# Optimization experiments

Measured on AMD Instinct MI355X. Metric: run time of the kernel, lower is better.

The kernel has to match this reference:

```python
import jax, jax.numpy as jnp
from jax import lax


D_MODEL = 1024
BATCH = 16
SEQ = 2048
DEPTH = 4
DEC_BATCH = 8
DEC_SEQ = 2048

HEAD_DIM = 64
HGRN_WIDTH = (3 * D_MODEL) // 8
HGRN_HEADS = HGRN_WIDTH // HEAD_DIM
RWKV_WIDTH = (3 * D_MODEL) // 8
RWKV_HEADS = RWKV_WIDTH // HEAD_DIM
CONV_WIDTH = D_MODEL - HGRN_WIDTH - RWKV_WIDTH
DECAY_LORA = 32
ICLR_LORA = 32
GATE_LORA = 64
CONV_KERNEL = 31
CONV_PAD = (CONV_KERNEL - 1) // 2
FFN_HIDDEN = 4 * D_MODEL
CHUNK = 32
LN_EPS = 1e-5
RMS_EPS = 1e-6
GN_EPS = 64e-5
DN_ALPHA = (2 * DEPTH) ** 0.25
DN_BETA = (8 * DEPTH) ** -0.25

N_HGRN_COLS = 5 * HGRN_WIDTH
N_RWKV_COLS = 3 * RWKV_WIDTH + 2 * DECAY_LORA + 2 * ICLR_LORA + GATE_LORA
N_CONV_COLS = 2 * CONV_WIDTH
N_IN = N_HGRN_COLS + N_RWKV_COLS + N_CONV_COLS
IN_SPLITS = (N_HGRN_COLS, N_HGRN_COLS + N_RWKV_COLS)
RWKV_SPLITS = (RWKV_WIDTH, 2 * RWKV_WIDTH, 3 * RWKV_WIDTH,
               3 * RWKV_WIDTH + 2 * DECAY_LORA,
               3 * RWKV_WIDTH + 2 * DECAY_LORA + 2 * ICLR_LORA)


def _layer_norm(x, g, b, eps=LN_EPS):
    xf = x.astype(jnp.float32)
    mu = jnp.mean(xf, -1, keepdims=True)
    var = jnp.mean(jnp.square(xf - mu), -1, keepdims=True)
    return ((xf - mu) * lax.rsqrt(var + eps) * g.astype(jnp.float32) + b.astype(jnp.float32)).astype(x.dtype)


def _fwd_bwd(t2):
    return jnp.stack([t2[0], jnp.flip(t2[1], axis=1)])


def _hgrn2_chunkwise(q, log_f, k, v):
    *lead, L, K = q.shape
    V = v.shape[-1]
    n = L // CHUNK
    def blk(t):
        return t.reshape(*lead, n, CHUNK, t.shape[-1])
    q, log_f, k, v = blk(q), blk(log_f), blk(k), blk(v)
    lam = jnp.cumsum(log_f, axis=-2)
    lam_end = lam[..., -1:, :]
    q_dec = q * jnp.exp(lam)
    k_inv = k * jnp.exp(-lam)
    k_end = k * jnp.exp(lam_end - lam)
    upto_t = jnp.tril(jnp.ones((CHUNK, CHUNK), dtype=bool))
    scores = jnp.where(upto_t, jnp.einsum('...tk,...sk->...ts', q_dec, k_inv), 0.0)
    o_intra = jnp.einsum('...ts,...sv->...tv', scores, v)
    d_state = jnp.einsum('...sk,...sv->...kv', k_end, v)
    block_decay = jnp.exp(lam_end[..., 0, :])

    def step(S, inp):
        dec, dS = inp
        return dec[..., None] * S + dS, S

    s0 = jnp.zeros((*lead, K, V), jnp.float32)
    _, s_in = lax.scan(step, s0, (jnp.moveaxis(block_decay, -2, 0), jnp.moveaxis(d_state, -3, 0)))
    s_in = jnp.moveaxis(s_in, 0, -3)
    o_inter = jnp.einsum('...tk,...kv->...tv', q_dec, s_in)
    return (o_intra + o_inter).reshape(*lead, L, V)


def _hgrn2_mixer(cols, lb, norm_g):
    B, L, _ = cols.shape
    q, f_fw, f_bw, inp, g = jnp.split(cols.astype(jnp.float32), 5, axis=-1)
    lb = lb.astype(jnp.float32)[:, None, None, :]
    f = lb + (1.0 - lb) * jax.nn.sigmoid(jnp.stack([f_fw, f_bw]))

    def heads(t2):
        t2 = _fwd_bwd(t2)
        return t2.reshape(2, B, L, HGRN_HEADS, HEAD_DIM).transpose(0, 1, 3, 2, 4)

    o = _hgrn2_chunkwise(heads(jnp.stack([q, q])), heads(jnp.log(f)), heads(1.0 - f),
                         heads(jnp.stack([inp, inp])))
    o = o[0] + jnp.flip(o[1], axis=2)
    o = o.transpose(0, 2, 1, 3)
    o = o * lax.rsqrt(jnp.mean(jnp.square(o), -1, keepdims=True) + RMS_EPS) \
        * norm_g.astype(jnp.float32).reshape(HGRN_HEADS, HEAD_DIM)
    return o.reshape(B, L, HGRN_WIDTH) * jax.nn.silu(g)


def _rwkv7_step(S, inp):
    r, decay, k, v, kk, a = inp
    sa = jnp.einsum('dbhvk,dbhk->dbhv', S, -kk)
    S = S * decay[..., None, :] + sa[..., None] * (kk * a)[..., None, :] + v[..., None] * k[..., None, :]
    o = jnp.einsum('dbhvk,dbhk->dbhv', S, r)
    return S, o


def _rwkv7_mixer(cols, shift_mu, w0, w_up, a0, a_up, g_up, k_k, k_a, r_k, gn_g, gn_b):
    B, L, _ = cols.shape
    H, K, W = RWKV_HEADS, HEAD_DIM, RWKV_WIDTH
    u = cols.astype(jnp.float32)
    u_prev = jnp.pad(u[:, :-1], ((0, 0), (1, 0), (0, 0)))
    u_next = jnp.pad(u[:, 1:], ((0, 0), (0, 1), (0, 0)))
    u = u + shift_mu[0] * (u_prev - u) + shift_mu[1] * (u_next - u)
    r, k, v, wd, ad, gd = jnp.split(u, list(RWKV_SPLITS), axis=-1)
    wd = jnp.tanh(wd).reshape(B, L, 2, DECAY_LORA)
    ad = ad.reshape(B, L, 2, ICLR_LORA)
    w = -jax.nn.softplus(-(w0[:, None, None, :] + jnp.einsum('bldr,drc->dblc', wd, w_up))) - 0.5
    decay = jnp.exp(-jnp.exp(w.astype(jnp.float32)))
    a = jax.nn.sigmoid((a0[:, None, None, :] + jnp.einsum('bldr,drc->dblc', ad, a_up)).astype(jnp.float32))
    g = jnp.einsum('blr,rc->blc', jax.nn.sigmoid(gd), g_up).astype(jnp.float32)
    kk = (k * k_k).reshape(B, L, H, K)
    kk = (kk / jnp.maximum(jnp.linalg.norm(kk, axis=-1, keepdims=True), 1e-12)).reshape(B, L, W)
    k_dir = (k * (1.0 + (a - 1.0) * k_a)).astype(jnp.float32)

    def seq(t2):
        t2 = _fwd_bwd(t2.astype(jnp.float32))
        return jnp.moveaxis(t2.reshape(2, B, L, H, K), 2, 0)

    def shared(t):
        return seq(jnp.stack([t, t]))

    s0 = jnp.zeros((2, B, H, K, K), jnp.float32)
    _, o = lax.scan(_rwkv7_step, s0, (shared(r), seq(decay), seq(k_dir), shared(v), shared(kk), seq(a)))
    o = jnp.moveaxis(o, 0, 2)
    o = o[0] + jnp.flip(o[1], axis=1)
    mu_o = jnp.mean(o, -1, keepdims=True)
    var_o = jnp.mean(jnp.square(o - mu_o), -1, keepdims=True)
    o = (o - mu_o) * lax.rsqrt(var_o + GN_EPS) * gn_g.reshape(H, K) + gn_b.reshape(H, K)
    rh = r.reshape(B, L, H, K)
    kh = (0.5 * (k_dir[0] + k_dir[1])).reshape(B, L, H, K)
    vh = v.reshape(B, L, H, K)
    bonus = jnp.sum(rh * kh * r_k, -1, keepdims=True) * vh
    return ((o + bonus).reshape(B, L, W) * g).astype(jnp.float32)


def _conv_mixer(cols, conv_w, conv_b, ln_g, ln_b):
    val, gate = jnp.split(cols, 2, axis=-1)
    z = val * jax.nn.sigmoid(gate)
    z = lax.conv_general_dilated(z, conv_w[:, None, :], window_strides=(1,),
                                 padding=[(CONV_PAD, CONV_PAD)],
                                 dimension_numbers=('NWC', 'WIO', 'NWC'),
                                 feature_group_count=CONV_WIDTH) + conv_b
    return jax.nn.silu(_layer_norm(z, ln_g, ln_b))


def _encode(x, ln_in_g, ln_in_b, hgrn_lb_logits, w_in, hgrn_norm_g, rwkv_shift_mu, rwkv_w0,
            rwkv_w_up, rwkv_a0, rwkv_a_up, rwkv_g_up, rwkv_k_k, rwkv_k_a, rwkv_r_k, rwkv_gn_g,
            rwkv_gn_b, conv_w, conv_b, conv_ln_g, conv_ln_b, w_out, ln1_g, ln1_b, w_ffn_up,
            w_ffn_down, ln2_g, ln2_b):
    x = _layer_norm(x, ln_in_g, ln_in_b)
    lb_all = jnp.cumsum(jax.nn.softmax(hgrn_lb_logits.astype(jnp.float32), axis=1), axis=1)[:, :DEPTH]
    for l in range(DEPTH):
        proj = jnp.einsum('bld,dn->bln', x, w_in[l])
        h_cols, r_cols, c_cols = jnp.split(proj, list(IN_SPLITS), axis=-1)
        y_h = _hgrn2_mixer(h_cols, lb_all[:, l], hgrn_norm_g[l]).astype(x.dtype)
        y_r = _rwkv7_mixer(r_cols, rwkv_shift_mu[l], rwkv_w0[l], rwkv_w_up[l], rwkv_a0[l],
                           rwkv_a_up[l], rwkv_g_up[l], rwkv_k_k[l], rwkv_k_a[l], rwkv_r_k[l],
                           rwkv_gn_g[l], rwkv_gn_b[l]).astype(x.dtype)
        y_c = _conv_mixer(c_cols, conv_w[l], conv_b[l], conv_ln_g[l], conv_ln_b[l]).astype(x.dtype)
        mix = jnp.concatenate([y_h, y_r, y_c], axis=-1)
        x = _layer_norm(DN_ALPHA * x + jnp.einsum('bld,de->ble', mix, w_out[l]), ln1_g[l], ln1_b[l])
        hid = jnp.square(jax.nn.relu(jnp.einsum('bld,df->blf', x, w_ffn_up[l])))
        x = _layer_norm(DN_ALPHA * x + jnp.einsum('blf,fd->bld', hid, w_ffn_down[l]), ln2_g[l], ln2_b[l])
    return x


def setup_inputs(seed: int = 0) -> dict:
    key = jax.random.key(seed)
    ks = jax.random.split(key, 32)
    f32 = jnp.float32
    D, W, R, C = D_MODEL, HGRN_WIDTH, RWKV_WIDTH, CONV_WIDTH

    def nrm(k, shape, scale):
        return scale * jax.random.normal(k, shape, f32)

    return {
        'x_prompt': nrm(ks[0], (BATCH, SEQ, D), 1.0),
        'x_sample': nrm(ks[1], (DEC_BATCH, DEC_SEQ, D), 1.0),
        'ln_in_g': 1.0 + nrm(ks[2], (D,), 0.02),
        'ln_in_b': nrm(ks[3], (D,), 0.02),
        'hgrn_lb_logits': nrm(ks[4], (2, DEPTH + 1, W), 0.1),
        'w_in': nrm(ks[5], (DEPTH, D, N_IN), D ** -0.5),
        'hgrn_norm_g': 1.0 + nrm(ks[6], (DEPTH, W), 0.02),
        'rwkv_shift_mu': jax.random.uniform(ks[7], (DEPTH, 2, N_RWKV_COLS), f32, 0.0, 0.5),
        'rwkv_w0': jax.random.uniform(ks[8], (DEPTH, 2, R), f32, -3.0, 1.0),
        'rwkv_w_up': nrm(ks[9], (DEPTH, 2, DECAY_LORA, R), 0.1 * DECAY_LORA ** -0.5),
        'rwkv_a0': nrm(ks[10], (DEPTH, 2, R), 0.5),
        'rwkv_a_up': nrm(ks[11], (DEPTH, 2, ICLR_LORA, R), 0.1 * ICLR_LORA ** -0.5),
        'rwkv_g_up': nrm(ks[12], (DEPTH, GATE_LORA, R), GATE_LORA ** -0.5),
        'rwkv_k_k': 0.85 + nrm(ks[13], (DEPTH, R), 0.05),
        'rwkv_k_a': 1.0 + nrm(ks[14], (DEPTH, R), 0.05),
        'rwkv_r_k': nrm(ks[15], (DEPTH, RWKV_HEADS, HEAD_DIM), 0.1),
        'rwkv_gn_g': 1.0 + nrm(ks[16], (DEPTH, R), 0.02),
        'rwkv_gn_b': nrm(ks[17], (DEPTH, R), 0.02),
        'conv_w': nrm(ks[18], (DEPTH, CONV_KERNEL, C), CONV_KERNEL ** -0.5),
        'conv_b': nrm(ks[19], (DEPTH, C), 0.02),
        'conv_ln_g': 1.0 + nrm(ks[20], (DEPTH, C), 0.02),
        'conv_ln_b': nrm(ks[21], (DEPTH, C), 0.02),
        'w_out': nrm(ks[22], (DEPTH, D, D), DN_BETA * D ** -0.5),
        'ln1_g': 1.0 + nrm(ks[23], (DEPTH, D), 0.02),
        'ln1_b': nrm(ks[24], (DEPTH, D), 0.02),
        'w_ffn_up': nrm(ks[25], (DEPTH, D, FFN_HIDDEN), DN_BETA * D ** -0.5),
        'w_ffn_down': nrm(ks[26], (DEPTH, FFN_HIDDEN, D), DN_BETA * FFN_HIDDEN ** -0.5),
        'ln2_g': 1.0 + nrm(ks[27], (DEPTH, D), 0.02),
        'ln2_b': nrm(ks[28], (DEPTH, D), 0.02),
    }


def reference(x_prompt, x_sample, ln_in_g, ln_in_b, hgrn_lb_logits, w_in, hgrn_norm_g, rwkv_shift_mu,
              rwkv_w0, rwkv_w_up, rwkv_a0, rwkv_a_up, rwkv_g_up, rwkv_k_k, rwkv_k_a, rwkv_r_k,
              rwkv_gn_g, rwkv_gn_b, conv_w, conv_b, conv_ln_g, conv_ln_b, w_out, ln1_g, ln1_b,
# ... rest of the reference not shown
```

## Files before the change

kernel.hip:

```cpp
#include <hip/hip_runtime.h>
#include <hip/hip_cooperative_groups.h>
#include <cstdio>
#include <cstdint>
namespace cg = cooperative_groups;

#define LAS __attribute__((address_space(3)))
typedef unsigned short bf16_t;
typedef short bf16x8 __attribute__((ext_vector_type(8)));
typedef float f32x4 __attribute__((ext_vector_type(4)));
typedef unsigned u32x4 __attribute__((ext_vector_type(4)));
typedef unsigned u32x2 __attribute__((ext_vector_type(2)));

constexpr int D = 1024, SEQL = 2048, NSEQ = 24, MROWS = NSEQ * SEQL, DEPTH = 4, FFN = 4096;
constexpr int NIN = 3776, NINP = 3840, PS = 4096;
constexpr int RW = 384, NRW = 1344;
constexpr int P_YC = 0, P_Q = 256, P_I = 640, P_FF = 1024, P_FB = 1408, P_G = 1792;
constexpr int P_RW = 2176, P_R = P_RW, P_K = P_RW + 384, P_V = P_RW + 768, P_WD = P_RW + 1152, P_AD = P_RW + 1216, P_GD = P_RW + 1280;
constexpr int P_CV = 3520, P_CG = 3776;
constexpr float LN_EPS = 1e-5f, RMS_EPS = 1e-6f, GN_EPS = 64e-5f;
constexpr float DN_ALPHA = 1.681792830507429f;

constexpr size_t OFF_WIN = 0, SZ_WIN = (size_t)NINP * D * 2;
constexpr size_t OFF_WOUT = OFF_WIN + SZ_WIN, SZ_WOUT = (size_t)D * D * 2;
constexpr size_t OFF_WUP = OFF_WOUT + SZ_WOUT, SZ_WUP = (size_t)FFN * D * 2;
// ... 174 lines not shown
#define PG8_SA(b, h) (((b) * 2 + (h)) * HTB)
#define PG8_SB(b, h) ((4 + (b) * 2 + (h)) * HTB)
#define PG8_STAGE(bufoff, gbase, voff) do { _Pragma("unroll") for (int _i = 0; _i < 2; ++_i) \
        __builtin_amdgcn_global_load_lds((const unsigned*)((const char*)(gbase) + (voff)[_i]), (LAS unsigned*)(lds + (bufoff) + ldsw + _i * 8192), 16, 0, 0); } while (0)
#define PG8_LDA(dst, b, h) do { _Pragma("unroll") for (int m = 0; m < 4; ++m) _Pragma("unroll") for (int k = 0; k < 2; ++k) dst[m][k] = *(const LAS bf16x8*)(lds + PG8_SA(b, h) + aoff + m * 2048 + k * 1024); } while (0)
#define PG8_LDB(dst, b, h) do { _Pragma("unroll") for (int n = 0; n < 2; ++n) _Pragma("unroll") for (int k = 0; k < 2; ++k) dst[n][k] = *(const LAS bf16x8*)(lds + PG8_SB(b, h) + boff + n * 2048 + k * 1024); } while (0)
#define PG8_MMA(ai, bj, At, Bt) do { __builtin_amdgcn_s_setprio(1); _Pragma("unroll") for (int m = 0; m < 4; ++m) _Pragma("unroll") for (int n = 0; n < 2; ++n) _Pragma("unroll") for (int k = 0; k < 2; ++k) \
        acc[ai][bj][m][n] = __builtin_amdgcn_mfma_f32_16x16x32_bf16(Bt[n][k], At[m][k], acc[ai][bj][m][n], 0, 0, 0); __builtin_amdgcn_s_setprio(0); } while (0)
#define PG8_WAIT_V(n) asm volatile("s_waitcnt vmcnt(" #n ")" ::: "memory")
#define PG8_WAIT_L(n) asm volatile("s_waitcnt lgkmcnt(" #n ")" ::: "memory")
#define PG8_BAR __builtin_amdgcn_s_barrier()
#define PG8_SCHED __builtin_amdgcn_sched_barrier(0)
    Unit cur, nxt; int ui = 0;
    if (!S.next(0, cur)) return;
    f32x4 acc[2][2][4][2];
#pragma unroll
    for (int a = 0; a < 2; ++a)
#pragma unroll
        for (int b = 0; b < 2; ++b)
#pragma unroll
            for (int m = 0; m < 4; ++m)
#pragma unroll
                for (int n = 0; n < 2; ++n) acc[a][b][m][n] = (f32x4){0.f, 0.f, 0.f, 0.f};
    bf16x8 At[4][2], B0[2][2], B1[2][2];
    const char* cA = (const char*)g.A + (size_t)cur.pm * tstepA; const char* cB = (const char*)g.Bt + (size_t)cur.pn * tstepB;
    PG8_STAGE(PG8_SB(0, 0), cB, voffB); PG8_STAGE(PG8_SA(0, 0), cA, voffA); PG8_STAGE(PG8_SB(0, 1), cB + hstepB, voffB); PG8_STAGE(PG8_SA(0, 1), cA + hstepA, voffA);
    if (wr == 1) PG8_BAR;
    PG8_WAIT_V(4); PG8_BAR;
    PG8_STAGE(PG8_SB(1, 0), cB + kstep, voffB); PG8_STAGE(PG8_SA(1, 0), cA + kstep, voffA); PG8_STAGE(PG8_SB(1, 1), cB + hstepB + kstep, voffB);
    PG8_WAIT_V(6); PG8_BAR;
    for (;;) {
        const bool has_next = S.next(ui + 1, nxt);
        const char* nA = has_next ? (const char*)g.A + (size_t)nxt.pm * tstepA : cA; const char* nB = has_next ? (const char*)g.Bt + (size_t)nxt.pn * tstepB : cB;
        for (int t = 0; t < nt; t += 2) {
            const bool last = (t == nt - 2);
            const char* a1 = cA + (size_t)(t + 1) * kstep;
            const char* a2 = last ? nA : cA + (size_t)(t + 2) * kstep; const char* b2 = last ? nB : cB + (size_t)(t + 2) * kstep;
            const char* a3 = a2 + kstep; const char* b3 = b2 + kstep;
            PG8_LDB(B0, 0, 0); PG8_SCHED; PG8_LDA(At, 0, 0); PG8_STAGE(PG8_SA(1, 1), a1 + hstepA, voffA);
            PG8_WAIT_L(8); PG8_BAR; PG8_WAIT_L(0); PG8_MMA(0, 0, At, B0); PG8_BAR; PG8_SCHED;
            PG8_LDB(B1, 0, 1); PG8_STAGE(PG8_SB(0, 0), b2, voffB);
            PG8_BAR; PG8_WAIT_L(0); PG8_MMA(0, 1, At, B1); PG8_BAR;
            PG8_LDA(At, 0, 1); PG8_STAGE(PG8_SA(0, 0), a2, voffA);
            PG8_BAR; PG8_WAIT_L(0); PG8_MMA(1, 0, At, B0); PG8_BAR; PG8_SCHED;
            PG8_STAGE(PG8_SB(0, 1), b2 + hstepB, voffB);
            PG8_WAIT_V(6); PG8_BAR; PG8_MMA(1, 1, At, B1); PG8_BAR;
            PG8_LDB(B0, 1, 0); PG8_SCHED; PG8_LDA(At, 1, 0); PG8_STAGE(PG8_SA(0, 1), a2 + hstepA, voffA);
            PG8_WAIT_L(8); PG8_BAR; PG8_WAIT_L(0); PG8_MMA(0, 0, At, B0); PG8_BAR; PG8_SCHED;
            PG8_LDB(B1, 1, 1); PG8_STAGE(PG8_SB(1, 0), b3, voffB);
            PG8_BAR; PG8_WAIT_L(0); PG8_MMA(0, 1, At, B1); PG8_BAR;
            PG8_LDA(At, 1, 1); PG8_STAGE(PG8_SA(1, 0), a3, voffA);
            PG8_BAR; PG8_WAIT_L(0); PG8_MMA(1, 0, At, B0); PG8_BAR; PG8_SCHED;
            PG8_STAGE(PG8_SB(1, 1), b3 + hstepB, voffB);
            PG8_WAIT_V(6); PG8_BAR; PG8_MMA(1, 1, At, B1); PG8_BAR;
        }
        E(acc, cur, wr, wc, fr, fq);
        if (!has_next) break;
#pragma unroll
        for (int a = 0; a < 2; ++a)
#pragma unroll
            for (int b = 0; b < 2; ++b)
#pragma unroll
                for (int m = 0; m < 4; ++m)
#pragma unroll
                    for (int n = 0; n < 2; ++n) acc[a][b][m][n] = (f32x4){0.f, 0.f, 0.f, 0.f};
        cur = nxt; cA = nA; cB = nB; ++ui;
    }
    PG8_WAIT_V(0);
    if (wr == 0) PG8_BAR;
    PG8_BAR;
#undef PG8_SA
#undef PG8_SB
#undef PG8_STAGE
#undef PG8_LDA
#undef PG8_LDB
#undef PG8_MMA
#undef PG8_WAIT_V
#undef PG8_WAIT_L
#undef PG8_BAR
#undef PG8_SCHED
}
}

__device__ __forceinline__ void transpose_item(const float* W, int Nsrc, int ksrc0, int nsrc0, bf16_t* WT, int K, int k0, int n0, LAS float* scr, int lane) {
#pragma unroll 8
    for (int i = 0; i < 32; ++i) { const int kk = 2 * i + (lane >> 5);
        scr[kk * 33 + (lane & 31)] = nsrc0 >= 0 ? W[(size_t)(ksrc0 + kk) * Nsrc + nsrc0 + (lane & 31)] : 0.f; }
    asm volatile("s_waitcnt lgkmcnt(0)" ::: "memory");
    const int c = lane & 7;
#pragma unroll
    for (int j = 0; j < 4; ++j) { const int n = (lane >> 3) + 8 * j; const LAS float* s = scr + (8 * c) * 33 + n;
        u32x4 o; o.x = pk2(s[0 * 33], s[1 * 33]); o.y = pk2(s[2 * 33], s[3 * 33]); o.z = pk2(s[4 * 33], s[5 * 33]); o.w = pk2(s[6 * 33], s[7 * 33]);
        *(u32x4*)(WT + (size_t)(n0 + n) * K + k0 + 8 * c) = o; }
    asm volatile("s_waitcnt lgkmcnt(0)" ::: "memory");
}
__device__ __forceinline__ int win_colmap(int n0) {
    if (n0 < 384) return n0;
    if (n0 < 768) return 1152 + (n0 - 384);
    if (n0 < 1152) return 384 + (n0 - 768);
    if (n0 < 1536) return 768 + (n0 - 1152);
    if (n0 < NIN) return n0;
    return -1;
}
__device__ __forceinline__ void convert_weights(const Params& p, int l, LAS unsigned char* lds, int widx, int nw) {
    const int tid_ = opaque_tid(); const int wave = tid_ >> 6, lane = tid_ & 63;
    LAS float* scr = (LAS float*)(lds + wave * 8448);
    bf16_t* win_t = (bf16_t*)(p.ws + OFF_WIN); bf16_t* wout_t = (bf16_t*)(p.ws + OFF_WOUT); bf16_t* wup_t = (bf16_t*)(p.ws + OFF_WUP); bf16_t* wdn_t = (bf16_t*)(p.ws + OFF_WDN);
    const float* w_in = p.in[5] + (size_t)l * D * NIN; const float* w_out = p.in[22] + (size_t)l * D * D;
    const float* w_up = p.in[25] + (size_t)l * D * FFN; const float* w_dn = p.in[26] + (size_t)l * FFN * D;
    constexpr int I_IN = (D / 64) * (NINP / 32), I_OUT = (D / 64) * (D / 32), I_UP = (D / 64) * (FFN / 32), I_DN = (FFN / 64) * (D / 32);
    for (int it = widx; it < I_IN + I_OUT + I_UP + I_DN; it += nw) {
        int r = it;
        if (r < I_IN) { const int nb = NINP / 32, kb = r / nb, n0 = (r % nb) * 32; transpose_item(w_in, NIN, kb * 64, win_colmap(n0), win_t, D, kb * 64, n0, scr, lane); continue; } r -= I_IN;
        if (r < I_OUT) { const int nb = D / 32, kb = r / nb, n0 = (r % nb) * 32, k0 = kb * 64; const int ks = k0 < 256 ? 768 + k0 : k0 - 256;
            transpose_item(w_out, D, ks, n0, wout_t, D, k0, n0, scr, lane); continue; } r -= I_OUT;
        if (r < I_UP) { const int nb = FFN / 32, kb = r / nb, n0 = (r % nb) * 32; transpose_item(w_up, FFN, kb * 64, n0, wup_t, D, kb * 64, n0, scr, lane); continue; } r -= I_UP;
        { const int nb = D / 32, kb = r / nb, n0 = (r % nb) * 32; transpose_item(w_dn, D, kb * 64, n0, wdn_t, FFN, kb * 64, n0, scr, lane); }
    }
}

__device__ __forceinline__ void ln_row(const float* src, float* dst32, bf16_t* dstb, const float* g, const float* b, int lane_) {
    int lane = lane_; asm volatile("" : "+v"(lane));
    const f32x4* xr = (const f32x4*)src + lane;
    f32x4 v[4]; float s = 0.f;
#pragma unroll
    for (int j = 0; j < 4; ++j) { v[j] = xr[64 * j]; s += (v[j].x + v[j].y) + (v[j].z + v[j].w); }
    const float mean = wave_sum(s) * (1.f / D); float s2 = 0.f;
#pragma unroll
    for (int j = 0; j < 4; ++j) { v[j] = v[j] - mean; s2 += (v[j].x * v[j].x + v[j].y * v[j].y) + (v[j].z * v[j].z + v[j].w * v[j].w); }
    const float rstd = rsqrtf(wave_sum(s2) * (1.f / D) + LN_EPS);
#pragma unroll
    for (int j = 0; j < 4; ++j) {
        const f32x4 gg = ((const f32x4*)g)[lane + 64 * j], bb = ((const f32x4*)b)[lane + 64 * j];
        f32x4 o = v[j] * rstd * gg + bb;
        ((f32x4*)dst32)[lane + 64 * j] = o;
        u32x2 w; w.x = pk2(o.x, o.y); w.y = pk2(o.z, o.w);
        ((u32x2*)dstb)[lane + 64 * j] = w;
    }
}

#define DSR128(dst, addr, off) asm volatile("ds_read_b128 %0, %1 offset:%2" : "=v"(dst) : "v"(addr), "n"(off))
#define DSR32(dst, addr, off) asm volatile("ds_read_b32 %0, %1 offset:%2" : "=v"(dst) : "v"(addr), "n"(off))
#define LGKM0() do { asm volatile("s_waitcnt lgkmcnt(0)" ::: "memory"); __builtin_amdgcn_sched_barrier(0); } while (0)
#define SCHEDB __builtin_amdgcn_sched_barrier(0)
__device__ __forceinline__ float xsum32(float x) { auto r = __builtin_amdgcn_permlane32_swap(__float_as_uint(x), __float_as_uint(x), false, false); return __uint_as_float(r[0]) + __uint_as_float(r[1]); }
__device__ __forceinline__ float xsum16(float x) { auto r = __builtin_amdgcn_permlane16_swap(__float_as_uint(x), __float_as_uint(x), false, false); return __uint_as_float(r[0]) + __uint_as_float(r[1]); }

constexpr int RTC = 32;
#define RW_ISSUE(BUF, bk, bv, vvn) do { \
    DSR128(BUF[0], bk, 0); DSR128(BUF[1], bk, 16); DSR128(BUF[2], bk, 32); DSR128(BUF[3], bk, 48); \
    DSR128(BUF[4], bk, 256); DSR128(BUF[5], bk, 272); DSR128(BUF[6], bk, 288); DSR128(BUF[7], bk, 304); \
    DSR128(BUF[8], bk, 512); DSR128(BUF[9], bk, 528); DSR128(BUF[10], bk, 544); DSR128(BUF[11], bk, 560); \
    DSR128(BUF[12], bk, 768); DSR128(BUF[13], bk, 784); DSR128(BUF[14], bk, 800); DSR128(BUF[15], bk, 816); \
    DSR128(BUF[16], bk, 1024); DSR128(BUF[17], bk, 1040); DSR128(BUF[18], bk, 1056); DSR128(BUF[19], bk, 1072); \
    DSR32(vvn, bv, 1280); } while (0)
#define RW_COMPUTE(BUF) do { \
    f32x4 sacc = S4[0] * BUF[0] + S4[1] * BUF[1]; sacc += S4[2] * BUF[2] + S4[3] * BUF[3]; \
    const float sa = -xsum16(xsum32((sacc.x + sacc.y) + (sacc.z + sacc.w))); \
    f32x4 oacc = (f32x4){0.f, 0.f, 0.f, 0.f}; \
    _Pragma("unroll") for (int i_ = 0; i_ < 4; ++i_) { f32x4 sv = S4[i_] * BUF[4 + i_] + (sa * BUF[8 + i_] + vv * BUF[12 + i_]); S4[i_] = sv; oacc += sv * BUF[16 + i_]; } \
    oval = xsum16(xsum32((oacc.x + oacc.y) + (oacc.z + oacc.w))); } while (0)

__device__ __forceinline__ void rwkv_scan_wg(const Params& p, int l, int pairIdx, LAS unsigned char* lds) {
    const int tid = opaque_tid(), wave = tid >> 6, lane = tid & 63;
    const int b = pairIdx / 6, h = pairIdx % 6;
    LAS float* ring = (LAS float*)lds;
    const int dir = wave >> 2, rq = wave & 3;
    const int c = h * 64 + lane;
    const bf16_t* proj = (const bf16_t*)(p.ws + OFF_PROJ);
    bf16_t* o_r = (bf16_t*)(p.ws + OFF_T);
    constexpr int NCH = SEQL / RTC;
    const int kp = lane >> 4, row = lane & 15, v0 = rq * 16 + row;
    f32x4 S4[4];
#pragma unroll
    for (int k = 0; k < 4; ++k) S4[k] = (f32x4){0.f, 0.f, 0.f, 0.f};
    f32x4 A[20], B[20]; float vv = 0.f, vvn = 0.f, oval = 0.f;
    const unsigned ring_addr = (unsigned)(unsigned long long)ring + (unsigned)(dir * RTC * 1536);
    const unsigned offk = ring_addr + kp * 64, offv = ring_addr + v0 * 4;
    bf16_t* orow = o_r + ((size_t)dir * MROWS + (size_t)b * SEQL) * RW + h * 64 + v0;
    const float w0c = p.in[8][(l * 2 + dir) * RW + c], a0c = p.in[10][(l * 2 + dir) * RW + c];
    const float kkc = p.in[13][l * RW + c], kac = p.in[14][l * RW + c];
    const float* mu0 = p.in[7] + (size_t)(l * 2 + 0) * NRW; const float* mu1 = mu0 + NRW;
    const float mr0 = mu0[c], mr1 = mu1[c], mk0 = mu0[384 + c], mk1 = mu1[384 + c], mv0 = mu0[768 + c], mv1 = mu1[768 + c];
    const int lcol = lane < 32 ? 1152 + dir * 32 + lane : 1216 + dir * 32 + (lane - 32);
    const float ml0 = mu0[lcol], ml1 = mu1[lcol];
    for (int chunk = 0; chunk < NCH; ++chunk) {
        {
            const int s0 = chunk * RTC + rq * 8;
            const int tlo = dir ? SEQL - 8 - s0 : s0;
            float rr[10], rk_[10], rv[10], rl[10];
#pragma unroll
            for (int q = 0; q < 10; ++q) {
                const int tr = tlo - 1 + q; const bool ok = (tr >= 0) && (tr < SEQL);
                const bf16_t* pr = proj + ((size_t)b * SEQL + (ok ? tr : 0)) * PS; const float m = ok ? 1.f : 0.f;
                rr[q] = m * bf2f(pr[P_R + c]); rk_[q] = m * bf2f(pr[P_K + c]); rv[q] = m * bf2f(pr[P_V + c]); rl[q] = m * bf2f(pr[P_RW + lcol]);
            }
            float rs[8], ks[8], vs[8], lo[8];
#pragma unroll
            for (int i = 0; i < 8; ++i) {
                const float rc = dir ? rr[8 - i] : rr[i + 1], rp = dir ? rr[7 - i] : rr[i], rn = dir ? rr[9 - i] : rr[i + 2];
                const float kc = dir ? rk_[8 - i] : rk_[i + 1], kp_ = dir ? rk_[7 - i] : rk_[i], kn = dir ? rk_[9 - i] : rk_[i + 2];
                const float vc = dir ? rv[8 - i] : rv[i + 1], vp = dir ? rv[7 - i] : rv[i], vn = dir ? rv[9 - i] : rv[i + 2];
                const float lc = dir ? rl[8 - i] : rl[i + 1], lp = dir ? rl[7 - i] : rl[i], ln = dir ? rl[9 - i] : rl[i + 2];
                rs[i] = rc + mr0 * (rp - rc) + mr1 * (rn - rc);
                ks[i] = kc + mk0 * (kp_ - kc) + mk1 * (kn - kc);
                vs[i] = vc + mv0 * (vp - vc) + mv1 * (vn - vc);
                lo[i] = lc + ml0 * (lp - lc) + ml1 * (ln - lc);
            }
            int zoff = 0; asm volatile("" : "+s"(zoff));
            float wup[32], aup[32];
            { const float* wu = p.in[9] + (size_t)((l * 2 + dir) * 32) * RW + c + zoff; const float* au = p.in[11] + (size_t)((l * 2 + dir) * 32) * RW + c + zoff;
#pragma unroll
              for (int r = 0; r < 32; ++r) { wup[r] = wu[(size_t)r * RW]; aup[r] = au[(size_t)r * RW]; } }
#pragma unroll
            for (int i = 0; i < 8; ++i) {
                const int sl = rq * 8 + i;
                const float e2 = __expf(2.f * lo[i]); const float th = 1.f - 2.f / (e2 + 1.f);
                const float x = lane < 32 ? th : lo[i];
                float wacc0 = w0c, wacc1 = 0.f, aacc0 = a0c, aacc1 = 0.f;
#pragma unroll
                for (int r = 0; r < 32; r += 2) {
                    wacc0 += rdlane(x, r) * wup[r]; wacc1 += rdlane(x, r + 1) * wup[r + 1];
                    aacc0 += rdlane(x, 32 + r) * aup[r]; aacc1 += rdlane(x, 33 + r) * aup[r + 1]; }
                const float wpre = wacc0 + wacc1, apre = aacc0 + aacc1;
                const float w = -__logf(1.f + __expf(-wpre)) - 0.5f;
                const float dec = __expf(-__expf(w));
                const float a = sigmoidf_(apre);
                float kk = ks[i] * kkc; const float n2 = wave_sum(kk * kk); kk = kk / fmaxf(sqrtf(n2), 1e-12f);
                const float kd = ks[i] * (1.f + (a - 1.f) * kac);
                LAS float* o = ring + (size_t)((dir * RTC + sl) * 6) * 64;
                o[0 * 64 + lane] = kk; o[1 * 64 + lane] = dec; o[2 * 64 + lane] = kk * a; o[3 * 64 + lane] = kd; o[4 * 64 + lane] = rs[i]; o[5 * 64 + lane] = vs[i];
            }
        }
        __syncthreads();
        {
            RW_ISSUE(A, offk, offv, vvn);
#pragma unroll 1
            for (int sl = 0; sl < RTC; sl += 2) {
                const unsigned bk1 = offk + (sl + 1) * 1536, bv1 = offv + (sl + 1) * 1536, bk2 = bk1 + 1536, bv2 = bv1 + 1536;
                const int s = chunk * RTC + sl;
                LGKM0(); vv = vvn; RW_ISSUE(B, bk1, bv1, vvn); SCHEDB; RW_COMPUTE(A); SCHEDB;
                if (kp == 0) { const int t = dir ? SEQL - 1 - s : s; orow[(size_t)t * RW] = (bf16_t)f2bf(oval); }
                LGKM0(); vv = vvn; RW_ISSUE(A, bk2, bv2, vvn); SCHEDB; RW_COMPUTE(B); SCHEDB;
                if (kp == 0) { const int t = dir ? SEQL - 2 - s : s + 1; orow[(size_t)t * RW] = (bf16_t)f2bf(oval); }
            }
            LGKM0();
        }
        __syncthreads();
    }
}

constexpr int TC = 16;
#define HG_ISSUE(BUF, bk, Q) do { \
    DSR128(BUF[0], bk, Q); DSR128(BUF[1], bk, Q + 16); DSR128(BUF[2], bk, Q + 32); DSR128(BUF[3], bk, Q + 48); \
    DSR128(BUF[4], bk, 256 + Q); DSR128(BUF[5], bk, 256 + Q + 16); DSR128(BUF[6], bk, 256 + Q + 32); DSR128(BUF[7], bk, 256 + Q + 48); \
    DSR128(BUF[8], bk, 512 + Q); DSR128(BUF[9], bk, 512 + Q + 16); DSR128(BUF[10], bk, 512 + Q + 32); DSR128(BUF[11], bk, 512 + Q + 48); } while (0)
#define HG_HALF(BUF, J) do { _Pragma("unroll") for (int i_ = 0; i_ < 4; ++i_) { \
    f32x4 sv = S4[4 * (J) + i_] * BUF[i_] + BUF[4 + i_] * iv; S4[4 * (J) + i_] = sv; oacc += sv * BUF[8 + i_]; } } while (0)

__device__ __forceinline__ void hgrn_scan_wg(const Params& p, int l, int grp, LAS unsigned char* lds) {
    const int tid = opaque_tid(), wave = tid >> 6, lane = tid & 63;
    constexpr int HTC = 16, NCH = SEQL / HTC;
    LAS float* ring = (LAS float*)lds;
    LAS float* lbt = (LAS float*)(lds + 4 * HTC * 4 * 64 * 4);
    bf16_t* proj = (bf16_t*)(p.ws + OFF_PROJ);
    for (int i = tid; i < 2 * RW; i += 512) { const int dr = i / RW, cc = i % RW; const float* lg = p.in[4] + (size_t)dr * 5 * RW + cc;
        float e[5], mx = -1e30f;
#pragma unroll
        for (int j = 0; j < 5; ++j) { e[j] = lg[j * RW]; mx = fmaxf(mx, e[j]); }
        float sum = 0.f, cum = 0.f;
#pragma unroll
        for (int j = 0; j < 5; ++j) { e[j] = __expf(e[j] - mx); sum += e[j]; if (j <= l) cum += e[j]; }
        lbt[i] = cum / sum; }
    __syncthreads();
    const int j = wave >> 1, half = wave & 1, kp = lane >> 5, col = half * 32 + (lane & 31);
    const int cch = grp * 4 + j;
    const int cdir = cch & 1, cb = (cch >> 1) / 6, chh = (cch >> 1) % 6;
    bf16_t* orow = proj + (size_t)cb * SEQL * PS + (cdir ? P_FB : P_FF) + chh * 64 + col;
    const bf16_t* prow = proj + (size_t)cb * SEQL * PS + chh * 64 + lane;
    const float lb = lbt[cdir * RW + chh * 64 + lane];
    f32x4 S4[8];
#pragma unroll
    for (int k = 0; k < 8; ++k) S4[k] = (f32x4){0.f, 0.f, 0.f, 0.f};
    f32x4 A[12], B[12], oacc = (f32x4){0.f, 0.f, 0.f, 0.f}; float iv = 0.f, ivn = 0.f;
    const unsigned ring_addr = (unsigned)(unsigned long long)ring;
    const unsigned cbase = ring_addr + (unsigned)((j * HTC) * 1024);
    const unsigned offk = cbase + kp * 128, offv = cbase + col * 4;
    for (int chunk = 0; chunk < NCH; ++chunk) {
        {
            float qv[8], fv[8], ivv[8];
#pragma unroll
            for (int i = 0; i < 8; ++i) {
                const int sl = half * 8 + i, s = chunk * HTC + sl, t = cdir ? SEQL - 1 - s : s;
                const bf16_t* pr = prow + (size_t)t * PS;
                qv[i] = bf2f(pr[P_Q]); fv[i] = bf2f(pr[cdir ? P_FB : P_FF]); ivv[i] = bf2f(pr[P_I]);
            }
#pragma unroll
            for (int i = 0; i < 8; ++i) {
                const int sl = half * 8 + i;
                const float f = lb + (1.f - lb) * sigmoidf_(fv[i]);
                LAS float* o = ring + (size_t)((j * HTC + sl) * 4) * 64;
                o[lane] = f; o[64 + lane] = 1.f - f; o[128 + lane] = qv[i]; o[192 + lane] = ivv[i];
            }
        }
        __syncthreads();
        {
            HG_ISSUE(A, offk, 0); DSR32(ivn, offv, 768);
#pragma unroll 1
            for (int sl = 0; sl < HTC; ++sl) {
                const unsigned bk = offk + sl * 1024, nbk = bk + 1024, nbv = offv + (sl + 1) * 1024;
                LGKM0(); iv = ivn; HG_ISSUE(B, bk, 64); SCHEDB; oacc = (f32x4){0.f, 0.f, 0.f, 0.f}; HG_HALF(A, 0); SCHEDB;
                LGKM0(); HG_ISSUE(A, nbk, 0); DSR32(ivn, nbv, 768); SCHEDB; HG_HALF(B, 1); SCHEDB;
                const float oval = xsum32((oacc.x + oacc.y) + (oacc.z + oacc.w));
                const int s = chunk * HTC + sl, t = cdir ? SEQL - 1 - s : s;
                if (kp == 0) orow[(size_t)t * PS] = (bf16_t)f2bf(oval);
            }
            LGKM0();
        }
        __syncthreads();
    }
}

__device__ __forceinline__ void conv_wg(const Params& p, int l, int first, int stride, LAS unsigned char* lds) {
    const int tid = opaque_tid(), wave = tid >> 6, lane = tid & 63;
    LAS float* z = (LAS float*)lds;
    LAS float* ot = (LAS float*)(lds + 62 * 256 * 4);
    bf16_t* proj = (bf16_t*)(p.ws + OFF_PROJ);
    const int ch = tid & 255, half = tid >> 8;
    float w[31];
#pragma unroll
    for (int j = 0; j < 31; ++j) w[j] = p.in[18][(size_t)(l * 31 + j) * 256 + ch];
    const float cb = p.in[19][l * 256 + ch];
    const f32x4 lg = ((const f32x4*)(p.in[20] + l * 256))[lane], lbv = ((const f32x4*)(p.in[21] + l * 256))[lane];
    for (int tile = first; tile < MROWS / 32; tile += stride) {
        const int row0 = tile * 32, b = row0 / SEQL, t0 = row0 % SEQL;
        for (int r = half; r < 62; r += 2) { const int t = t0 - 15 + r; float zz = 0.f;
            if (t >= 0 && t < SEQL) { const bf16_t* pr = proj + ((size_t)b * SEQL + t) * PS; zz = bf2f(pr[P_CV + ch]) * sigmoidf_(bf2f(pr[P_CG + ch])); }
            z[r * 256 + ch] = zz; }
        __syncthreads();
#pragma unroll 4
        for (int tt = 0; tt < 16; ++tt) { const int tok = half * 16 + tt; float acc = cb;
#pragma unroll
            for (int j = 0; j < 31; ++j) acc += w[j] * z[(tok + j) * 256 + ch];
            ot[tok * 256 + ch] = acc; }
        __syncthreads();
#pragma unroll
        for (int q = 0; q < 4; ++q) { const int tok = wave * 4 + q;
            f32x4 v = *(const LAS f32x4*)(ot + tok * 256 + lane * 4);
            const float mean = wave_sum((v.x + v.y) + (v.z + v.w)) * (1.f / 256.f);
            v = v - mean;
            const float var = wave_sum((v.x * v.x + v.y * v.y) + (v.z * v.z + v.w * v.w)) * (1.f / 256.f);
            const float rstd = rsqrtf(var + LN_EPS);
            f32x4 y = v * rstd * lg + lbv;
            y.x = y.x * sigmoidf_(y.x); y.y = y.y * sigmoidf_(y.y); y.z = y.z * sigmoidf_(y.z); y.w = y.w * sigmoidf_(y.w);
            u32x2 wv; wv.x = pk2(y.x, y.y); wv.y = pk2(y.z, y.w);
            *(u32x2*)(proj + (size_t)(row0 + tok) * PS + P_YC + lane * 4) = wv; }
        __syncthreads();
    }
}

__device__ __forceinline__ void combine_phase(const Params& p, int l, int widx, int nw, LAS unsigned char* lds) {
    const int tid = opaque_tid(), lane = tid & 63;
    bf16_t* proj = (bf16_t*)(p.ws + OFF_PROJ);
    const bf16_t* o_r = (const bf16_t*)(p.ws + OFF_T);
    LAS unsigned* WA = (LAS unsigned*)lds;
    LAS unsigned* WG = (LAS unsigned*)(lds + 49152);
    {
        const float* aup = p.in[11] + (size_t)(l * 2 * 32) * RW; const float* gup = p.in[12] + (size_t)(l * 64) * RW;
        for (int i = tid; i < 2 * 32 * 3 * 64; i += 512) { const int ln = i & 63, hp = (i >> 6) % 3, dr = i / 192; const float* s = aup + (size_t)dr * RW + (2 * hp) * 64 + ln; WA[i] = pk2(s[0], s[64]); }
        for (int i = tid; i < 64 * 3 * 64; i += 512) { const int ln = i & 63, hp = (i >> 6) % 3, r = i / 192; const float* s = gup + (size_t)r * RW + (2 * hp) * 64 + ln; WG[i] = pk2(s[0], s[64]); }
    }
    __syncthreads();
    const float* mu0 = p.in[7] + (size_t)(l * 2 + 0) * NRW; const float* mu1 = mu0 + NRW;
    const float mad0 = mu0[1216 + lane], mad1 = mu1[1216 + lane], mgd0 = mu0[1280 + lane], mgd1 = mu1[1280 + lane];
    for (int g4 = widx; g4 < MROWS / 2; g4 += nw) {
        const int row0 = g4 * 2;
        float adv[2], sgv[2];
#pragma unroll
        for (int tt = 0; tt < 2; ++tt) { const int row = row0 + tt, t = row % SEQL; const bf16_t* pr = proj + (size_t)row * PS;
            const bool hp = t > 0, hn = t < SEQL - 1; const bf16_t* pp = hp ? pr - PS : pr; const bf16_t* pn = hn ? pr + PS : pr; const float fp = hp ? 1.f : 0.f, fn = hn ? 1.f : 0.f;
            const float ac = bf2f(pr[P_AD + lane]), ap = fp * bf2f(pp[P_AD + lane]), an = fn * bf2f(pn[P_AD + lane]);
            const float gc = bf2f(pr[P_GD + lane]), gp = fp * bf2f(pp[P_GD + lane]), gn = fn * bf2f(pn[P_GD + lane]);
            adv[tt] = ac + mad0 * (ap - ac) + mad1 * (an - ac);
            sgv[tt] = sigmoidf_(gc + mgd0 * (gp - gc) + mgd1 * (gn - gc)); }
        float A0[2][6], A1[2][6], G[2][6];
#pragma unroll
        for (int tt = 0; tt < 2; ++tt)
#pragma unroll
            for (int h = 0; h < 6; ++h) { A0[tt][h] = 0.f; A1[tt][h] = 0.f; G[tt][h] = 0.f; }
#pragma unroll 4
        for (int r = 0; r < 32; ++r) {
            float w0[6], w1[6];
#pragma unroll
            for (int hp = 0; hp < 3; ++hp) { const unsigned u0 = WA[(r * 3 + hp) * 64 + lane], u1 = WA[((32 + r) * 3 + hp) * 64 + lane];
                w0[2 * hp] = __uint_as_float(u0 << 16); w0[2 * hp + 1] = __uint_as_float(u0 & 0xffff0000u); w1[2 * hp] = __uint_as_float(u1 << 16); w1[2 * hp + 1] = __uint_as_float(u1 & 0xffff0000u); }
#pragma unroll
            for (int tt = 0; tt < 2; ++tt) { const float s0 = rdlane(adv[tt], r), s1 = rdlane(adv[tt], 32 + r);
// ... 135 lines not shown
```

Measured before the change: 14.77 ms.

## Factor RWKV decay into cumulative scaling and compute LoRA with MFMA

The per-step diagonal decay multiply in the RWKV scan is removed. Keys, queries and removal vectors are pre-scaled by the cumulative decay (exp of the running log-decay sum) within 8-step sub-chunks, and the state is rescaled once per sub-chunk. This cuts the per-step LDS reads from 20 to 16 vectors and drops one multiply per state element. The 32-rank decay/iclr LoRA projections now use bf16 MFMA instructions through LDS staging instead of lane-broadcast FMAs. The costs are lower LoRA precision (bf16) and a risk of overflow or underflow from exp of the cumulative decay inside each sub-chunk.

```diff
diff --git a/kernel.hip b/kernel.hip
--- a/kernel.hip
+++ b/kernel.hip
@@ -350,19 +350,19 @@
     DSR128(BUF[4], bk, 256); DSR128(BUF[5], bk, 272); DSR128(BUF[6], bk, 288); DSR128(BUF[7], bk, 304); \
     DSR128(BUF[8], bk, 512); DSR128(BUF[9], bk, 528); DSR128(BUF[10], bk, 544); DSR128(BUF[11], bk, 560); \
     DSR128(BUF[12], bk, 768); DSR128(BUF[13], bk, 784); DSR128(BUF[14], bk, 800); DSR128(BUF[15], bk, 816); \
-    DSR128(BUF[16], bk, 1024); DSR128(BUF[17], bk, 1040); DSR128(BUF[18], bk, 1056); DSR128(BUF[19], bk, 1072); \
-    DSR32(vvn, bv, 1280); } while (0)
+    DSR32(vvn, bv, 1024); } while (0)
 #define RW_COMPUTE(BUF) do { \
     f32x4 sacc = S4[0] * BUF[0] + S4[1] * BUF[1]; sacc += S4[2] * BUF[2] + S4[3] * BUF[3]; \
-    const float sa = -xsum16(xsum32((sacc.x + sacc.y) + (sacc.z + sacc.w))); \
+    const float sa = xsum16(xsum32((sacc.x + sacc.y) + (sacc.z + sacc.w))); \
     f32x4 oacc = (f32x4){0.f, 0.f, 0.f, 0.f}; \
-    _Pragma("unroll") for (int i_ = 0; i_ < 4; ++i_) { f32x4 sv = S4[i_] * BUF[4 + i_] + (sa * BUF[8 + i_] + vv * BUF[12 + i_]); S4[i_] = sv; oacc += sv * BUF[16 + i_]; } \
+    _Pragma("unroll") for (int i_ = 0; i_ < 4; ++i_) { f32x4 sv = S4[i_] + (sa * BUF[4 + i_] + vv * BUF[8 + i_]); S4[i_] = sv; oacc += sv * BUF[12 + i_]; } \
     oval = xsum16(xsum32((oacc.x + oacc.y) + (oacc.z + oacc.w))); } while (0)
 
 __device__ __forceinline__ void rwkv_scan_wg(const Params& p, int l, int pairIdx, LAS unsigned char* lds) {
     const int tid = opaque_tid(), wave = tid >> 6, lane = tid & 63;
     const int b = pairIdx / 6, h = pairIdx % 6;
     LAS float* ring = (LAS float*)lds;
+    LAS float* lam = (LAS float*)(lds + 81920);
     const int dir = wave >> 2, rq = wave & 3;
     const int c = h * 64 + lane;
     const bf16_t* proj = (const bf16_t*)(p.ws + OFF_PROJ);
@@ -372,8 +372,9 @@
     f32x4 S4[4];
 #pragma unroll
     for (int k = 0; k < 4; ++k) S4[k] = (f32x4){0.f, 0.f, 0.f, 0.f};
-    f32x4 A[20], B[20]; float vv = 0.f, vvn = 0.f, oval = 0.f;
-    const unsigned ring_addr = (unsigned)(unsigned long long)ring + (unsigned)(dir * RTC * 1536);
+    f32x4 A[16], B[16]; float vv = 0.f, vvn = 0.f, oval = 0.f;
+    const unsigned ring_addr = (unsigned)(unsigned long long)ring + (unsigned)(dir * RTC * 1280);
+    const unsigned lam_addr = (unsigned)(unsigned long long)lam + (unsigned)(dir * 4 * 256) + kp * 64;
     const unsigned offk = ring_addr + kp * 64, offv = ring_addr + v0 * 4;
     bf16_t* orow = o_r + ((size_t)dir * MROWS + (size_t)b * SEQL) * RW + h * 64 + v0;
     const float w0c = p.in[8][(l * 2 + dir) * RW + c], a0c = p.in[10][(l * 2 + dir) * RW + c];
@@ -382,6 +383,13 @@
     const float mr0 = mu0[c], mr1 = mu1[c], mk0 = mu0[384 + c], mk1 = mu1[384 + c], mv0 = mu0[768 + c], mv1 = mu1[768 + c];
     const int lcol = lane < 32 ? 1152 + dir * 32 + lane : 1216 + dir * 32 + (lane - 32);
     const float ml0 = mu0[lcol], ml1 = mu1[lcol];
+    bf16x8 Bw[4], Ba[4];
+    {   const float* wu = p.in[9] + (size_t)((l * 2 + dir) * 32) * RW + h * 64 + (lane & 15); const float* au = p.in[11] + (size_t)((l * 2 + dir) * 32) * RW + h * 64 + (lane & 15);
+#pragma unroll
+        for (int ct = 0; ct < 4; ++ct)
+#pragma unroll
+            for (int jj = 0; jj < 8; ++jj) { const int r = (lane >> 4) * 8 + jj;
+                Bw[ct][jj] = (short)f2bf(wu[(size_t)r * RW + ct * 16]); Ba[ct][jj] = (short)f2bf(au[(size_t)r * RW + ct * 16]); } }
     for (int chunk = 0; chunk < NCH; ++chunk) {
         {
             const int s0 = chunk * RTC + rq * 8;
@@ -405,42 +413,65 @@
                 vs[i] = vc + mv0 * (vp - vc) + mv1 * (vn - vc);
                 lo[i] = lc + ml0 * (lp - lc) + ml1 * (ln - lc);
             }
-            int zoff = 0; asm volatile("" : "+s"(zoff));
-            float wup[32], aup[32];
-            { const float* wu = p.in[9] + (size_t)((l * 2 + dir) * 32) * RW + c + zoff; const float* au = p.in[11] + (size_t)((l * 2 + dir) * 32) * RW + c + zoff;
-#pragma unroll
-              for (int r = 0; r < 32; ++r) { wup[r] = wu[(size_t)r * RW]; aup[r] = au[(size_t)r * RW]; } }
+            LAS unsigned short* xs = (LAS unsigned short*)(lds + 86016 + wave * 4096);
+#pragma unroll
+            for (int i = 0; i < 8; ++i) {
+                const float e2 = __expf(2.f * lo[i]); const float th = 1.f - 2.f / (e2 + 1.f);
+                xs[i * 64 + lane] = (unsigned short)f2bf(lane < 32 ? th : lo[i]);
+            }
+            const bf16x8 Aw = *(const LAS bf16x8*)(xs + (lane & 15) * 64 + (lane >> 4) * 8);
+            const bf16x8 Aa = *(const LAS bf16x8*)(xs + (lane & 15) * 64 + 32 + (lane >> 4) * 8);
+            f32x4 Dw[4], Da[4];
+#pragma unroll
+            for (int ct = 0; ct < 4; ++ct) {
+                Dw[ct] = __builtin_amdgcn_mfma_f32_16x16x32_bf16(Aw, Bw[ct], (f32x4){0.f, 0.f, 0.f, 0.f}, 0, 0, 0);
+                Da[ct] = __builtin_amdgcn_mfma_f32_16x16x32_bf16(Aa, Ba[ct], (f32x4){0.f, 0.f, 0.f, 0.f}, 0, 0, 0);
+            }
+            LAS float* wsf = (LAS float*)xs;
+            if (lane < 32) {
+#pragma unroll
+                for (int ct = 0; ct < 4; ++ct)
+#pragma unroll
+                    for (int jj = 0; jj < 4; ++jj) {
+                        wsf[((lane >> 4) * 4 + jj) * 64 + ct * 16 + (lane & 15)] = Dw[ct][jj];
+                        wsf[(8 + (lane >> 4) * 4 + jj) * 64 + ct * 16 + (lane & 15)] = Da[ct][jj];
+                    }
+            }
+            float lamr = 0.f;
 #pragma unroll
             for (int i = 0; i < 8; ++i) {
                 const int sl = rq * 8 + i;
-                const float e2 = __expf(2.f * lo[i]); const float th = 1.f - 2.f / (e2 + 1.f);
-                const float x = lane < 32 ? th : lo[i];
-                float wacc0 = w0c, wacc1 = 0.f, aacc0 = a0c, aacc1 = 0.f;
-#pragma unroll
-                for (int r = 0; r < 32; r += 2) {
-                    wacc0 += rdlane(x, r) * wup[r]; wacc1 += rdlane(x, r + 1) * wup[r + 1];
-                    aacc0 += rdlane(x, 32 + r) * aup[r]; aacc1 += rdlane(x, 33 + r) * aup[r + 1]; }
-                const float wpre = wacc0 + wacc1, apre = aacc0 + aacc1;
+                const float wpre = w0c + wsf[i * 64 + lane], apre = a0c + wsf[(8 + i) * 64 + lane];
                 const float w = -__logf(1.f + __expf(-wpre)) - 0.5f;
-                const float dec = __expf(-__expf(w));
+                const float ew = __expf(w);
                 const float a = sigmoidf_(apre);
                 float kk = ks[i] * kkc; const float n2 = wave_sum(kk * kk); kk = kk / fmaxf(sqrtf(n2), 1e-12f);
                 const float kd = ks[i] * (1.f + (a - 1.f) * kac);
-                LAS float* o = ring + (size_t)((dir * RTC + sl) * 6) * 64;
-                o[0 * 64 + lane] = kk; o[1 * 64 + lane] = dec; o[2 * 64 + lane] = kk * a; o[3 * 64 + lane] = kd; o[4 * 64 + lane] = rs[i]; o[5 * 64 + lane] = vs[i];
-            }
+                const float Lprev = __expf(-lamr); lamr += ew; const float Lcur = __expf(-lamr), Linv = __expf(lamr);
+                LAS float* o = ring + (size_t)((dir * RTC + sl) * 5) * 64;
+                o[0 * 64 + lane] = -kk * Lprev; o[1 * 64 + lane] = kk * a * Linv; o[2 * 64 + lane] = kd * Linv; o[3 * 64 + lane] = rs[i] * Lcur; o[4 * 64 + lane] = vs[i];
+            }
+            lam[(dir * 4 + rq) * 64 + lane] = __expf(-lamr);
         }
         __syncthreads();
         {
             RW_ISSUE(A, offk, offv, vvn);
 #pragma unroll 1
-            for (int sl = 0; sl < RTC; sl += 2) {
-                const unsigned bk1 = offk + (sl + 1) * 1536, bv1 = offv + (sl + 1) * 1536, bk2 = bk1 + 1536, bv2 = bv1 + 1536;
-                const int s = chunk * RTC + sl;
-                LGKM0(); vv = vvn; RW_ISSUE(B, bk1, bv1, vvn); SCHEDB; RW_COMPUTE(A); SCHEDB;
-                if (kp == 0) { const int t = dir ? SEQL - 1 - s : s; orow[(size_t)t * RW] = (bf16_t)f2bf(oval); }
-                LGKM0(); vv = vvn; RW_ISSUE(A, bk2, bv2, vvn); SCHEDB; RW_COMPUTE(B); SCHEDB;
-                if (kp == 0) { const int t = dir ? SEQL - 2 - s : s + 1; orow[(size_t)t * RW] = (bf16_t)f2bf(oval); }
+            for (int sub = 0; sub < 4; ++sub) {
+#pragma unroll 1
+                for (int it = 0; it < 4; ++it) {
+                    const int sl = sub * 8 + it * 2;
+                    const unsigned bk1 = offk + (sl + 1) * 1280, bv1 = offv + (sl + 1) * 1280, bk2 = bk1 + 1280, bv2 = bv1 + 1280;
+                    const int s = chunk * RTC + sl;
+                    LGKM0(); vv = vvn; RW_ISSUE(B, bk1, bv1, vvn); SCHEDB; RW_COMPUTE(A); SCHEDB;
+                    if (kp == 0) { const int t = dir ? SEQL - 1 - s : s; orow[(size_t)t * RW] = (bf16_t)f2bf(oval); }
+                    LGKM0(); vv = vvn; RW_ISSUE(A, bk2, bv2, vvn); SCHEDB; RW_COMPUTE(B); SCHEDB;
+                    if (kp == 0) { const int t = dir ? SEQL - 2 - s : s + 1; orow[(size_t)t * RW] = (bf16_t)f2bf(oval); }
+                }
+                {   f32x4 L0, L1, L2, L3; const unsigned la = lam_addr + sub * 256;
+                    DSR128(L0, la, 0); DSR128(L1, la, 16); DSR128(L2, la, 32); DSR128(L3, la, 48);
+                    LGKM0();
+                    S4[0] *= L0; S4[1] *= L1; S4[2] *= L2; S4[3] *= L3; SCHEDB; }
             }
             LGKM0();
         }
```

Result: faster. 13.80 ms (-6.6%).
